# Optimization experiments

Measured on AMD Instinct MI355X. Metric: run time of the kernel, lower is better.

The kernel has to match this reference:

```python
import math
import jax, jax.numpy as jnp
from jax import lax
import numpy as np

D_MODEL = 1024
BATCH = 8
SEQ = 8192
DEPTH = 1

GRID_W = 64
CTX_LEN = 256
DA_HEADS = 8
DA_DH = 64
DA_DV = 2 * DA_DH
Q_BLOCK = 128
GLA_HEADS = 4
GLA_DK = D_MODEL // (2 * GLA_HEADS)
GLA_DV = D_MODEL // GLA_HEADS
GLA_GATE_RANK = 16
GLA_GATE_NORM = 16.0
GLA_CHUNK = 64
D_FF = 4 * D_MODEL
ROPE_THETA = 10000.0
ROPE_AXIS_DIM = DA_DH // 2
N_BRANCH = 2
N_MOD = 6
EPS = 1e-6
IN_WIDTHS = (DA_HEADS * 2 * DA_DH,
             DA_HEADS * 2 * DA_DH,
             DA_HEADS * DA_DV,
             GLA_HEADS * GLA_DK,
             GLA_HEADS * GLA_DK,
             GLA_HEADS * GLA_DV,
             2 * GLA_GATE_RANK,
             GLA_HEADS * GLA_DV,
             N_BRANCH * D_MODEL)
D_IN = sum(IN_WIDTHS)


def rms_norm(x, gain):
    xf = x.astype(jnp.float32)
    y = xf * lax.rsqrt(jnp.mean(xf * xf, axis=-1, keepdims=True) + EPS)
    return (y * gain.astype(jnp.float32)).astype(x.dtype)


def modulate(x, shift, scale):
    return x * (1.0 + scale) + shift


def axial_angles(T):
    rows = T // GRID_W
    r, col = jnp.meshgrid(jnp.arange(rows), jnp.arange(GRID_W), indexing='ij')
    inv = ROPE_THETA ** (-jnp.arange(0, ROPE_AXIS_DIM, 2, dtype=jnp.float32) / ROPE_AXIS_DIM)
    ang_r = r.reshape(-1, 1).astype(jnp.float32) * inv
    ang_c = col.reshape(-1, 1).astype(jnp.float32) * inv
    return ang_r, ang_c


def rotate_half_pairs(x, ang):
    cos = jnp.cos(ang)[:, None, None, :].astype(x.dtype)
    sin = jnp.sin(ang)[:, None, None, :].astype(x.dtype)
    x1, x2 = jnp.split(x, 2, axis=-1)
    return jnp.concatenate([x1 * cos - x2 * sin, x2 * cos + x1 * sin], axis=-1)


def axial_rope(x, ang_r, ang_c):
    return jnp.concatenate([rotate_half_pairs(x[..., :ROPE_AXIS_DIM], ang_r),
                            rotate_half_pairs(x[..., ROPE_AXIS_DIM:], ang_c)], axis=-1)


def diff_attend(q, k, v, lam):
    B, Tq = q.shape[:2]
    nblk = Tq // Q_BLOCK
    qb = q.reshape(B, nblk, Q_BLOCK, DA_HEADS, 2, DA_DH).swapaxes(0, 1)
    scale = DA_DH ** -0.5

    def block(qi):
        s = jnp.einsum('bqhcd,bkhcd->bhcqk', qi, k).astype(jnp.float32) * scale
        p = jax.nn.softmax(s, axis=-1)
        p = p[:, :, 0] - lam * p[:, :, 1]
        return jnp.einsum('bhqk,bkhe->bqhe', p.astype(v.dtype), v)

    o = lax.map(block, qb)
    return o.swapaxes(0, 1).reshape(B, Tq, DA_HEADS, DA_DV)


def gla_chunk_scan(q, k, v, g, state):
    B, H, T, _ = q.shape
    dv = v.shape[-1]
    n = T // GLA_CHUNK

    def chunks(a):
        return jnp.moveaxis(a.astype(jnp.float32).reshape(B, H, n, GLA_CHUNK, a.shape[-1]), 2, 0)

    tri = jnp.tril(jnp.ones((GLA_CHUNK, GLA_CHUNK), dtype=bool))[:, :, None]

    def step(S, inp):
        qc, kc, vc, gc = inp
        b = jnp.cumsum(gc, axis=2)
        o_inter = jnp.einsum('bhik,bhkv->bhiv', qc * jnp.exp(b), S)
        diff = b[:, :, :, None, :] - b[:, :, None, :, :]
        decay = jnp.where(tri, jnp.exp(jnp.where(tri, diff, 0.0)), 0.0)
        A = jnp.einsum('bhik,bhjk,bhijk->bhij', qc, kc, decay)
        o_intra = jnp.einsum('bhij,bhjv->bhiv', A, vc)
        b_last = b[:, :, -1:]
        S = jnp.exp(b_last)[:, :, 0, :, None] * S + jnp.einsum(
            'bhjk,bhjv->bhkv', kc * jnp.exp(b_last - b), vc)
        return S, o_inter + o_intra

    S, o = lax.scan(step, state.astype(jnp.float32), (chunks(q), chunks(k), chunks(v), chunks(g)))
    return jnp.moveaxis(o, 0, 2).reshape(B, H, T, dv), S


def gla_final_state(k, v, g):
    b = jnp.cumsum(g.astype(jnp.float32), axis=2)
    w = jnp.exp(b[:, :, -1:] - b)
    return jnp.einsum('bhtk,bhtv->bhkv', k.astype(jnp.float32) * w, v.astype(jnp.float32))


def flip_t(a):
    return jnp.flip(a, axis=2)


def gla_bidir(q, k, v, g_f, g_b, S_f, S_b):
    o_f, _ = gla_chunk_scan(q, k, v, g_f, S_f)
    o_b, _ = gla_chunk_scan(flip_t(q), flip_t(k), flip_t(v), flip_t(g_b), S_b)
    return o_f + flip_t(o_b)


def project(h, w_in, w_gate_up, b_gate_up):
    B, T = h.shape[:2]
    parts = jnp.split(h @ w_in, np.cumsum(IN_WIDTHS)[:-1].tolist(), axis=-1)
    da_q, da_k, da_v, gq, gk, gv, g_low, g_out, merge = parts
    da_q = da_q.reshape(B, T, DA_HEADS, 2, DA_DH)
    da_k = da_k.reshape(B, T, DA_HEADS, 2, DA_DH)
    da_v = da_v.reshape(B, T, DA_HEADS, DA_DV)

    def heads(a, d):
        return a.reshape(B, T, GLA_HEADS, d).transpose(0, 2, 1, 3)

    gq = heads(gq, GLA_DK) * (GLA_DK ** -0.5)
    gk = heads(gk, GLA_DK)
    gv = heads(gv, GLA_DV)
    gate = jnp.einsum('btzr,zrk->btzk', g_low.reshape(B, T, 2, GLA_GATE_RANK), w_gate_up) + b_gate_up
    gate = jax.nn.log_sigmoid(gate.astype(jnp.float32)) / GLA_GATE_NORM
    g_f = heads(gate[:, :, 0], GLA_DK)
    g_b = heads(gate[:, :, 1], GLA_DK)
    return da_q, da_k, da_v, gq, gk, gv, g_f, g_b, g_out, merge


def finish_and_merge(o_da, o_gla, g_out, merge, p, lam_init):
    B, T = o_da.shape[:2]
    y_da = (rms_norm(o_da, p['da_head_norm']) * (1.0 - lam_init)).reshape(B, T, DA_HEADS * DA_DV)
    o_gla = jnp.swapaxes(o_gla, 1, 2).astype(g_out.dtype)
    y_gla = (rms_norm(o_gla, p['gla_head_norm'])
             * jax.nn.silu(g_out.reshape(B, T, GLA_HEADS, GLA_DV))).reshape(B, T, GLA_HEADS * GLA_DV)
    gates = jax.nn.sigmoid(merge).reshape(B, T, N_BRANCH, D_MODEL)
    y = gates[:, :, 0] * (y_da @ p['w_branch_da']) + gates[:, :, 1] * (y_gla @ p['w_branch_gla'])
    return y @ p['w_out']


def sq_relu_mlp(h, w_ff1, w_ff2):
    return jnp.square(jax.nn.relu(h @ w_ff1)) @ w_ff2


def trunk_layer(x, ctx, mod_lat, mod_ctx, p, layer_idx, update_ctx):
    T = x.shape[1]
    lam_init = 0.8 - 0.6 * math.exp(-0.3 * layer_idx)
    f32 = jnp.float32
    lam = (jnp.exp(jnp.sum(p['lambda_q1'].astype(f32) * p['lambda_k1'].astype(f32)))
           - jnp.exp(jnp.sum(p['lambda_q2'].astype(f32) * p['lambda_k2'].astype(f32))) + lam_init)
    sh1, sc1, gt1, sh2, sc2, gt2 = jnp.split(mod_lat, N_MOD, axis=-1)
    csh1, csc1, cgt1, csh2, csc2, cgt2 = jnp.split(mod_ctx, N_MOD, axis=-1)

    h = modulate(rms_norm(x, p['pre_norm1']), sh1, sc1)
    hc = modulate(rms_norm(ctx, p['pre_norm1']), csh1, csc1)
    da_q, da_k, da_v, gq, gk, gv, g_f, g_b, g_out, merge = project(h, p['w_in'], p['w_gate_up'], p['b_gate_up'])
    cda_q, cda_k, cda_v, cgq, cgk, cgv, cg_f, cg_b, cg_out, cmerge = project(hc, p['w_in'], p['w_gate_up'], p['b_gate_up'])

    ang_r, ang_c = axial_angles(T)
    q_lat = axial_rope(da_q, ang_r, ang_c)
    k_lat = axial_rope(da_k, ang_r, ang_c)
    k_all = jnp.concatenate([k_lat, cda_k], axis=1)
    v_all = jnp.concatenate([da_v, cda_v], axis=1)
    o_da = diff_attend(q_lat, k_all, v_all, lam)

    S_f = gla_final_state(cgk, cgv, cg_f)
    S_b = gla_final_state(flip_t(cgk), flip_t(cgv), flip_t(cg_b))
    o_gla = gla_bidir(gq, gk, gv, g_f, g_b, S_f, S_b)

    y = finish_and_merge(o_da, o_gla, g_out, merge, p, lam_init)
    x_new = x + gt1 * rms_norm(y, p['post_norm1'])

    h2 = modulate(rms_norm(x_new, p['pre_norm2']), sh2, sc2)
    x_new = x_new + gt2 * rms_norm(sq_relu_mlp(h2, p['w_ff1'], p['w_ff2']), p['post_norm2'])

    if update_ctx:
        o_da_c = diff_attend(cda_q, cda_k, cda_v, lam)
        zero_state = jnp.zeros_like(S_f)
        o_gla_c = gla_bidir(cgq, cgk, cgv, cg_f, cg_b, zero_state, zero_state)
        yc = finish_and_merge(o_da_c, o_gla_c, cg_out, cmerge, p, lam_init)
        ctx = ctx + cgt1 * rms_norm(yc, p['post_norm1'])
        hc2 = modulate(rms_norm(ctx, p['pre_norm2']), csh2, csc2)
        ctx = ctx + cgt2 * rms_norm(sq_relu_mlp(hc2, p['w_ff1'], p['w_ff2']), p['post_norm2'])
    return x_new, ctx


def setup_inputs(seed: int = 0) -> dict:
    key = jax.random.key(seed)
    ks = jax.random.split(key, 26)
    D = D_MODEL
    nrm = jax.random.normal
    f32 = jnp.float32

    def gain(k, d):
        return 1.0 + 0.05 * nrm(k, (DEPTH, d), f32)

    return {
        'x': nrm(ks[0], (BATCH, SEQ, D), f32),
        'c': nrm(ks[1], (BATCH, D), f32),
        'ctx': nrm(ks[2], (BATCH, CTX_LEN, D), f32),
        'c_ctx': nrm(ks[3], (D,), f32),
        'w_mod': nrm(ks[4], (DEPTH, D, N_MOD * D), f32) * (0.5 * D ** -0.5),
        'b_mod': 0.01 * nrm(ks[5], (DEPTH, N_MOD * D), f32),
        'pre_norm1': gain(ks[6], D),
        'w_in': nrm(ks[7], (DEPTH, D, D_IN), f32) * D ** -0.5,
        'w_gate_up': nrm(ks[8], (DEPTH, 2, GLA_GATE_RANK, GLA_HEADS * GLA_DK), f32) * GLA_GATE_RANK ** -0.5,
        'b_gate_up': 0.1 * nrm(ks[9], (DEPTH, 2, GLA_HEADS * GLA_DK), f32),
        'lambda_q1': 0.1 * nrm(ks[10], (DEPTH, DA_DH), f32),
        'lambda_k1': 0.1 * nrm(ks[11], (DEPTH, DA_DH), f32),
        'lambda_q2': 0.1 * nrm(ks[12], (DEPTH, DA_DH), f32),
        'lambda_k2': 0.1 * nrm(ks[13], (DEPTH, DA_DH), f32),
        'da_head_norm': gain(ks[14], DA_DV),
        'gla_head_norm': gain(ks[15], GLA_DV),
        'w_branch_da': nrm(ks[16], (DEPTH, DA_HEADS * DA_DV, D), f32) * (DA_HEADS * DA_DV) ** -0.5,
        'w_branch_gla': nrm(ks[17], (DEPTH, GLA_HEADS * GLA_DV, D), f32) * (GLA_HEADS * GLA_DV) ** -0.5,
        'w_out': nrm(ks[18], (DEPTH, D, D), f32) * D ** -0.5,
        'post_norm1': gain(ks[19], D),
        'pre_norm2': gain(ks[20], D),
        'w_ff1': nrm(ks[21], (DEPTH, D, D_FF), f32) * D ** -0.5,
        'w_ff2': nrm(ks[22], (DEPTH, D_FF, D), f32) * D_FF ** -0.5,
        'post_norm2': gain(ks[23], D),
    }


def reference(x, c, ctx, c_ctx, w_mod, b_mod, pre_norm1, w_in, w_gate_up, b_gate_up,
              lambda_q1, lambda_k1, lambda_q2, lambda_k2, da_head_norm, gla_head_norm,
              w_branch_da, w_branch_gla, w_out, post_norm1, pre_norm2, w_ff1, w_ff2, post_norm2):
    for layer in range(DEPTH):
        mod_lat = (jax.nn.silu(c) @ w_mod[layer] + b_mod[layer])[:, None, :]
        mod_ctx = (jax.nn.silu(c_ctx) @ w_mod[layer] + b_mod[layer])[None, None, :]
        p = {
            'pre_norm1': pre_norm1[layer], 'w_in': w_in[layer],
            'w_gate_up': w_gate_up[layer], 'b_gate_up': b_gate_up[layer],
            'lambda_q1': lambda_q1[layer], 'lambda_k1': lambda_k1[layer],
            'lambda_q2': lambda_q2[layer], 'lambda_k2': lambda_k2[layer],
            'da_head_norm': da_head_norm[layer], 'gla_head_norm': gla_head_norm[layer],
            'w_branch_da': w_branch_da[layer], 'w_branch_gla': w_branch_gla[layer],
            'w_out': w_out[layer], 'post_norm1': post_norm1[layer],
            'pre_norm2': pre_norm2[layer], 'w_ff1': w_ff1[layer], 'w_ff2': w_ff2[layer],
            'post_norm2': post_norm2[layer],
        }
        x, ctx = trunk_layer(x, ctx, mod_lat, mod_ctx, p, layer, layer + 1 < DEPTH)
    return x
```

## Files before the change

### kernel.hip

```cpp
#include <hip/hip_runtime.h>
#include <hip/hip_cooperative_groups.h>
#include <cstdio>
namespace cg = cooperative_groups;

typedef unsigned short bf16_t;
typedef short bf16x8 __attribute__((ext_vector_type(8)));
typedef float f32x16 __attribute__((ext_vector_type(16)));
typedef float f32x4 __attribute__((ext_vector_type(4)));
typedef float f32x2 __attribute__((ext_vector_type(2)));
typedef __bf16 bf2_t __attribute__((ext_vector_type(2)));
typedef _Float16 h4_t __attribute__((ext_vector_type(4)));

#define DI __device__ __forceinline__
#define MFMA32(a, b, c) __builtin_amdgcn_mfma_f32_32x32x16_bf16((a), (b), (c), 0, 0, 0)

constexpr int NT = 512;
constexpr int TLAT = 8192, NB = 8, NLAT = 65536, NROW = 67584, TKV = 8448;
constexpr float EPS = 1e-6f;
constexpr size_t MiB = 1048576;
constexpr size_t OFF_WIN = 0;
constexpr size_t OFF_WDA = OFF_WIN + 8448ull * 1024 * 2;
constexpr size_t OFF_WGLA = OFF_WDA + 2 * MiB;
constexpr size_t OFF_WOUT = OFF_WGLA + 2 * MiB;
constexpr size_t OFF_WFF1 = OFF_WOUT + 2 * MiB;
// ... 343 lines not shown
            const float scl = isq ? 0.08838834764831845f : 1.0f;
            bf16_t* dst = (isq ? gq : gk) + (size_t)row * 512 + c;
#pragma unroll
            for (int ni = 0; ni < 4; ++ni) {
                uint2 u; u.x = pk2(v[ni][0] * scl, v[ni][1] * scl); u.y = pk2(v[ni][2] * scl, v[ni][3] * scl);
                *(uint2*)(dst + 16 * ni + 4 * q) = u;
            }
        } else if (cb < 5120) {
        } else if (cb < 6144) {
            if (!lat) return;
            bf16_t* dst = sg + (size_t)row * 1024 + (cb - 5120);
#pragma unroll
            for (int ni = 0; ni < 4; ++ni) {
                float s[4];
#pragma unroll
                for (int j = 0; j < 4; ++j) { const float xx = v[ni][j]; s[j] = xx * sigmoidf_(xx); }
                uint2 u; u.x = pk2(s[0], s[1]); u.y = pk2(s[2], s[3]);
                *(uint2*)(dst + 16 * ni + 4 * q) = u;
            }
        } else if (cb < 8192) {
            if (!lat) return;
            bf16_t* dst = mg + (size_t)row * 2048 + (cb - 6144);
#pragma unroll
            for (int ni = 0; ni < 4; ++ni) {
                uint2 u; u.x = pk2(sigmoidf_(v[ni][0]), sigmoidf_(v[ni][1])); u.y = pk2(sigmoidf_(v[ni][2]), sigmoidf_(v[ni][3]));
                *(uint2*)(dst + 16 * ni + 4 * q) = u;
            }
        } else {
            float* dst = glow + (size_t)row * 32;
#pragma unroll
            for (int ni = 0; ni < 2; ++ni) *(f32x4*)(dst + 16 * ni + 4 * q) = v[ni];
        }
    }
};

struct EpiGate0 {
    bf16_t* mg;
    DI void operator()(int row, int cb, const f32x4 (&v)[4], int q) const {
#pragma unroll
        for (int ni = 0; ni < 4; ++ni) {
            const int col = cb + 16 * ni + 4 * q;
            const uint2 m = *(const uint2*)(mg + (size_t)row * 2048 + col);
            uint2 u; u.x = pk2(v[ni][0] * bflo(m.x), v[ni][1] * bfhi(m.x)); u.y = pk2(v[ni][2] * bflo(m.y), v[ni][3] * bfhi(m.y));
            *(uint2*)(mg + (size_t)row * 2048 + col) = u;
        }
    }
};
struct EpiGate1 {
    bf16_t* Y; const bf16_t* mg;
    DI void operator()(int row, int cb, const f32x4 (&v)[4], int q) const {
#pragma unroll
        for (int ni = 0; ni < 4; ++ni) {
            const int col = cb + 16 * ni + 4 * q;
            const uint2 m = *(const uint2*)(mg + (size_t)row * 2048 + 1024 + col);
            const uint2 pr = *(const uint2*)(mg + (size_t)row * 2048 + col);
            uint2 u; u.x = pk2(bflo(pr.x) + v[ni][0] * bflo(m.x), bfhi(pr.x) + v[ni][1] * bfhi(m.x));
            u.y = pk2(bflo(pr.y) + v[ni][2] * bflo(m.y), bfhi(pr.y) + v[ni][3] * bfhi(m.y));
            *(uint2*)(Y + (size_t)row * 1024 + col) = u;
        }
    }
};
template <int ACT>
struct EpiStore {
    bf16_t* O; int ldo;
    DI void operator()(int row, int cb, const f32x4 (&v)[4], int q) const {
#pragma unroll
        for (int ni = 0; ni < 4; ++ni) {
            float s[4];
#pragma unroll
            for (int j = 0; j < 4; ++j) { float xx = v[ni][j]; if (ACT == 1) { xx = fmaxf(xx, 0.f); xx = xx * xx; } s[j] = xx; }
            uint2 u; u.x = pk2(s[0], s[1]); u.y = pk2(s[2], s[3]);
            *(uint2*)(O + (size_t)row * ldo + cb + 16 * ni + 4 * q) = u;
        }
    }
};

DI float quad_max(float v) { v = fmaxf(v, __shfl_xor(v, 16)); v = fmaxf(v, __shfl_xor(v, 32)); return v; }
DI bf16x8 pack8(const f32x4& a, const f32x4& b) {
    typedef unsigned u32x4 __attribute__((ext_vector_type(4)));
    const u32x4 u = {pk2(a[0], a[1]), pk2(a[2], a[3]), pk2(b[0], b[1]), pk2(b[2], b[3])};
    return __builtin_bit_cast(bf16x8, u);
}

template <bool FAST>
DI void attn_kloop(char* smem, char* sdst, const bf16_t* gk0, const bf16_t* gk1, const bf16_t* gv, int comp, int krow0, int ksw, int l15, int qd,
                   const bf16x8 (&qf)[2][2], f32x4 (&O)[2][8], float (&m)[2], float (&l)[2]) {
#define ATT_STAGE(buf, kt_) do { _Pragma("unroll") for (int jj = 0; jj < 2; ++jj) { \
            GLDS16(gk0 + (size_t)((kt_) * 128 + 64 * jj) * 64, sdst + (buf) * 65536 + jj * 8192); \
            GLDS16(gk1 + (size_t)((kt_) * 128 + 64 * jj) * 64, sdst + (buf) * 65536 + 16384 + jj * 8192); } \
            _Pragma("unroll") for (int jj = 0; jj < 4; ++jj) GLDS16(gv + (size_t)(32 * jj) * TKV + (kt_) * 128, sdst + (buf) * 65536 + 32768 + jj * 8192); } while (0)
#define KFRAG(sub_, t_, kd_) (*(const bf16x8*)(skc + (32 * (sub_) + krow0 + 4 * (t_)) * 128 + (((4 * (kd_) + qd) ^ ksw) << 4)))
#define VFRAG(sub_, dt_) (*(const bf16x8*)(sb + 32768 + (16 * (dt_) + l15) * 256 + (((4 * (sub_) + qd) ^ l15) << 4)))
    ATT_STAGE(0, 0);
    asm volatile("s_waitcnt vmcnt(0)" ::: "memory");
    __syncthreads();
    f32x4 sinit[2];
#pragma unroll
    for (int qt = 0; qt < 2; ++qt) { const float v0 = FAST ? -m[qt] : 0.f; sinit[qt] = (f32x4){v0, v0, v0, v0}; }
    constexpr int NKT = TKV / 128;
    for (int kt = 0; kt < NKT; ++kt) {
        const int cur = kt & 1;
        if (kt + 1 < NKT) ATT_STAGE(cur ^ 1, kt + 1);
        const char* sb = smem + cur * 65536;
        const char* skc = sb + comp * 16384;
        if (FAST) {
            bf16x8 kf[2][2];
#pragma unroll
            for (int t = 0; t < 2; ++t)
#pragma unroll
                for (int kd = 0; kd < 2; ++kd) kf[t][kd] = KFRAG(0, t, kd);
            f32x4 Sn[2][2];
#pragma unroll
            for (int qt = 0; qt < 2; ++qt)
#pragma unroll
                for (int t = 0; t < 2; ++t) { Sn[qt][t] = MFMA16(kf[t][0], qf[qt][0], sinit[qt]); Sn[qt][t] = MFMA16(kf[t][1], qf[qt][1], Sn[qt][t]); }
#pragma unroll
            for (int sub = 0; sub < 4; ++sub) {
                f32x4 Sc[2][2];
#pragma unroll
                for (int qt = 0; qt < 2; ++qt)
#pragma unroll
                    for (int t = 0; t < 2; ++t) Sc[qt][t] = Sn[qt][t];
                bf16x8 va[4], vb[4];
#pragma unroll
                for (int dt = 0; dt < 4; ++dt) va[dt] = VFRAG(sub, dt);
                if (sub < 3) {
#pragma unroll
                    for (int t = 0; t < 2; ++t)
#pragma unroll
                        for (int kd = 0; kd < 2; ++kd) kf[t][kd] = KFRAG(sub + 1, t, kd);
                }
                __builtin_amdgcn_sched_barrier(0);
                bf16x8 pb[2];
#pragma unroll
                for (int qt = 0; qt < 2; ++qt) {
                    f32x4 p0, p1;
#pragma unroll
                    for (int i = 0; i < 4; ++i) { p0[i] = __builtin_amdgcn_exp2f(Sc[qt][0][i]); p1[i] = __builtin_amdgcn_exp2f(Sc[qt][1][i]); l[qt] += p0[i] + p1[i]; }
                    pb[qt] = pack8(p0, p1);
                }
#pragma unroll
                for (int dt = 0; dt < 4; ++dt) vb[dt] = VFRAG(sub, 4 + dt);
                __builtin_amdgcn_sched_barrier(0);
#pragma unroll
                for (int dt = 0; dt < 4; ++dt) {
                    O[0][dt] = MFMA16(va[dt], pb[0], O[0][dt]);
                    O[1][dt] = MFMA16(va[dt], pb[1], O[1][dt]);
                    if (sub < 3) Sn[dt >> 1][dt & 1] = MFMA16(kf[dt & 1][0], qf[dt >> 1][0], sinit[dt >> 1]);
                }
#pragma unroll
                for (int dt = 0; dt < 4; ++dt) {
                    O[0][4 + dt] = MFMA16(vb[dt], pb[0], O[0][4 + dt]);
                    O[1][4 + dt] = MFMA16(vb[dt], pb[1], O[1][4 + dt]);
                    if (sub < 3) Sn[dt >> 1][dt & 1] = MFMA16(kf[dt & 1][1], qf[dt >> 1][1], Sn[dt >> 1][dt & 1]);
                }
            }
        } else {
#pragma unroll 1
            for (int sub = 0; sub < 4; ++sub) {
                f32x4 S[2][2];
#pragma unroll
                for (int qt = 0; qt < 2; ++qt)
#pragma unroll
                    for (int t = 0; t < 2; ++t) { S[qt][t] = MFMA16(KFRAG(sub, t, 0), qf[qt][0], sinit[qt]); S[qt][t] = MFMA16(KFRAG(sub, t, 1), qf[qt][1], S[qt][t]); }
                bf16x8 pb[2];
#pragma unroll
                for (int qt = 0; qt < 2; ++qt) {
                    float mt = fmaxf(fmaxf(fmaxf(S[qt][0][0], S[qt][0][1]), fmaxf(S[qt][0][2], S[qt][0][3])), fmaxf(fmaxf(S[qt][1][0], S[qt][1][1]), fmaxf(S[qt][1][2], S[qt][1][3])));
                    mt = quad_max(mt);
                    if (mt > m[qt]) {
                        const float al = __builtin_amdgcn_exp2f(m[qt] - mt);
                        l[qt] *= al;
#pragma unroll
                        for (int dt = 0; dt < 8; ++dt) O[qt][dt] *= al;
                        m[qt] = mt;
                    }
                    f32x4 p0, p1;
#pragma unroll
                    for (int i = 0; i < 4; ++i) { p0[i] = __builtin_amdgcn_exp2f(S[qt][0][i] - m[qt]); p1[i] = __builtin_amdgcn_exp2f(S[qt][1][i] - m[qt]); l[qt] += p0[i] + p1[i]; }
                    pb[qt] = pack8(p0, p1);
                }
#pragma unroll
                for (int dt = 0; dt < 8; ++dt) {
                    const bf16x8 vf = VFRAG(sub, dt);
                    O[0][dt] = MFMA16(vf, pb[0], O[0][dt]);
                    O[1][dt] = MFMA16(vf, pb[1], O[1][dt]);
                }
            }
        }
        asm volatile("s_waitcnt vmcnt(0)" ::: "memory");
        __syncthreads();
    }
#undef ATT_STAGE
#undef KFRAG
#undef VFRAG
}

DI void phase_attn(const Params& p, char* smem) {
    const int tid = get_tid(), lane = tid & 63, w = tid >> 6, l15 = lane & 15, qd = lane >> 4;
    const int g = w >> 1, comp = w & 1;
    const bf16_t* Q = (const bf16_t*)(p.ws + R_Q);
    const bf16_t* Kk = (const bf16_t*)(p.ws + R_K);
    const bf16_t* Vt = (const bf16_t*)(p.ws + R_VT);
    const float* kmax = (const float*)(p.ws + OFF_KMAX);
    bf16_t* YDA = (bf16_t*)(p.ws + R_H);
    float d1 = 0.f, d2 = 0.f;
    for (int i = 0; i < 64; ++i) { d1 += p.lq1[i] * p.lk1[i]; d2 += p.lq2[i] * p.lk2[i]; }
    const float lam = __expf(d1) - __expf(d2) + 0.2f;
    const int krs = 8 * w + (lane >> 3), kcs = (lane & 7) ^ (((lane >> 4) & 1) | ((w & 3) << 1));
    const int vrs = 4 * w + (lane >> 4), vcs = (lane & 15) ^ ((4 * w + (lane >> 4)) & 15);
    const int krow0 = 8 * (l15 >> 2) + (l15 & 3);
    const int ksw = ((l15 >> 1) & 1) | (((l15 >> 2) & 3) << 1);
    float* xbuf = (float*)smem + g * 4096;
    char* sdst = smem + w * 1024;
    for (int id = blockIdx.x; id < 4096; id += gridDim.x) {
        const int x = id & 7, j = id >> 3, bh = (j >> 6) * 8 + x, qti = j & 63;
        const int b = bh >> 3, h = bh & 7;
        bf16x8 qf[2][2];
        float mb[2];
        const float kb = sqrtf(kmax[(bh * 2 + comp) * 2] + kmax[(bh * 2 + comp) * 2 + 1]);
#pragma unroll
        for (int qt = 0; qt < 2; ++qt) {
            const bf16_t* qp = Q + ((size_t)(bh * 2 + comp) * TLAT + qti * 128 + g * 32 + 16 * qt + l15) * 64 + qd * 8;
            qf[qt][0] = *(const bf16x8*)qp; qf[qt][1] = *(const bf16x8*)(qp + 32);
            float qn = 0.f;
#pragma unroll
            for (int kd = 0; kd < 2; ++kd)
#pragma unroll
                for (int e = 0; e < 8; ++e) { const float qv = __uint_as_float(((unsigned)(unsigned short)qf[qt][kd][e]) << 16); qn += qv * qv; }
            qn = quad_sum(qn);
            mb[qt] = sqrtf(qn) * kb * 1.01f + 1e-3f;
        }
        const bf16_t* gk0 = Kk + ((size_t)(bh * 2 + 0) * TKV + krs) * 64 + kcs * 8;
        const bf16_t* gk1 = gk0 + (size_t)TKV * 64;
        const bf16_t* gv = Vt + ((size_t)bh * 128 + vrs) * TKV + vcs * 8;
        f32x4 O[2][8];
#pragma unroll
        for (int qt = 0; qt < 2; ++qt)
#pragma unroll
            for (int d = 0; d < 8; ++d) O[qt][d] = (f32x4){0.f, 0.f, 0.f, 0.f};
        float m[2], l[2] = {0.f, 0.f};
        const int slow = __syncthreads_or(!(mb[0] <= 60.0f && mb[1] <= 60.0f));
        if (!slow) { m[0] = mb[0]; m[1] = mb[1]; attn_kloop<true>(smem, sdst, gk0, gk1, gv, comp, krow0, ksw, l15, qd, qf, O, m, l); }
        else { m[0] = -INFINITY; m[1] = -INFINITY; attn_kloop<false>(smem, sdst, gk0, gk1, gv, comp, krow0, ksw, l15, qd, qf, O, m, l); }
        l[0] = quad_sum(l[0]); l[1] = quad_sum(l[1]);
        if (comp == 1) {
#pragma unroll
            for (int qt = 0; qt < 2; ++qt) {
                const float i1 = lam / l[qt];
#pragma unroll
                for (int d = 0; d < 8; ++d)
#pragma unroll
                    for (int i = 0; i < 4; ++i) xbuf[((qt * 8 + d) * 4 + i) * 64 + lane] = O[qt][d][i] * i1;
            }
        }
        __syncthreads();
        if (comp == 0) {
#pragma unroll
            for (int qt = 0; qt < 2; ++qt) {
                const float i0 = 1.0f / l[qt];
                float ss = 0.f;
#pragma unroll
                for (int d = 0; d < 8; ++d)
#pragma unroll
                    for (int i = 0; i < 4; ++i) { const float o = O[qt][d][i] * i0 - xbuf[((qt * 8 + d) * 4 + i) * 64 + lane]; O[qt][d][i] = o; ss += o * o; }
                ss = quad_sum(ss);
                const float rs = rsqrtf(ss * (1.0f / 128.0f) + EPS) * 0.8f;
                const int t = qti * 128 + g * 32 + 16 * qt + l15;
                bf16_t* dst = YDA + ((size_t)b * TLAT + t) * 1024 + h * 128;
#pragma unroll
                for (int d = 0; d < 8; ++d) {
                    const int dv = 16 * d + 4 * qd;
                    const f32x4 hn = *(const f32x4*)(p.da_hn + dv);
                    uint2 u; u.x = pk2(O[qt][d][0] * rs * hn.x, O[qt][d][1] * rs * hn.y); u.y = pk2(O[qt][d][2] * rs * hn.z, O[qt][d][3] * rs * hn.w);
                    *(uint2*)(dst + dv) = u;
                }
            }
        }
    }
}

DI void phase_gate(const Params& p, char* smem) {
    const int tid = get_tid();
    const float* glow = (const float*)(p.ws + OFF_GLOW);
    float* sg = (float*)smem;
    float wf[16], wb[16];
#pragma unroll
    for (int r = 0; r < 16; ++r) { wf[r] = p.w_gate_up[(size_t)r * 512 + tid]; wb[r] = p.w_gate_up[(size_t)(16 + r) * 512 + tid]; }
    const float biasf = p.b_gate_up[tid], biasb = p.b_gate_up[512 + tid];
    _Float16* BF = (_Float16*)(p.ws + R_BF);
    _Float16* BB = (_Float16*)(p.ws + R_BB);
    for (int ch = blockIdx.x; ch < 1056; ch += gridDim.x) {
        __syncthreads();
        *(f32x4*)(sg + tid * 4) = *(const f32x4*)(glow + (size_t)ch * 2048 + tid * 4);
        __syncthreads();
        float run = 0.f;
#pragma unroll 4
        for (int i = 0; i < 64; ++i) {
            const float* gl = sg + i * 32;
            float a = biasf;
#pragma unroll
            for (int r = 0; r < 16; ++r) a = fmaf(gl[r], wf[r], a);
            const float ls = fminf(a, 0.f) - __logf(1.0f + __expf(-fabsf(a)));
            run += ls * (1.0f / 16.0f);
            BF[(size_t)(ch * 64 + i) * 512 + tid] = (_Float16)run;
        }
        run = 0.f;
#pragma unroll 4
        for (int i = 63; i >= 0; --i) {
            const float* gl = sg + i * 32 + 16;
            float a = biasb;
#pragma unroll
            for (int r = 0; r < 16; ++r) a = fmaf(gl[r], wb[r], a);
            const float ls = fminf(a, 0.f) - __logf(1.0f + __expf(-fabsf(a)));
            run += ls * (1.0f / 16.0f);
            BB[(size_t)(ch * 64 + i) * 512 + tid] = (_Float16)run;
        }
    }
}

struct GlaRegs { uint2 k[2][2], q[2][2], bb[2][2], bl[2][2]; uint4 v[4]; };

DI void phase_gla(const Params& p, char* smem) {
    const int tid = get_tid(), lane = tid & 63, w = tid >> 6, l31 = lane & 31, hh = lane >> 5;
    const int unit = blockIdx.x, dir = unit & 1, bh = unit >> 1, b = bh >> 2, h = bh & 3;
    const bf16_t* gq = (const bf16_t*)(p.ws + R_GQ);
    const bf16_t* gk = (const bf16_t*)(p.ws + R_GK);
    const bf16_t* gvT = (const bf16_t*)(p.ws + R_GVT) + (size_t)bh * 256 * TKV;
    const _Float16* B16 = (const _Float16*)(p.ws + (dir ? R_BB : R_BF));
    bf16_t* Oo = (bf16_t*)(p.ws + (dir ? R_OB : R_OF));
    char* sQt = smem;
    char* sKt = smem + 16384;
    char* sKh = smem + 32768;
    char* sVT = smem + 49152;
    char* sA = smem + 81920;
    float* sD = (float*)(smem + 90112);
    f32x16 S[4];
#pragma unroll
    for (int k = 0; k < 4; ++k)
#pragma unroll
        for (int e = 0; e < 16; ++e) S[k][e] = 0.f;
    const int sw = (l31 >> 1) & 7;
    GlaRegs R;
    auto chunk_info = [&](int step, int& rowbase, int& tcol, bool& emit) {
        if (step < 4) { const int cc = dir ? 3 - step : step; rowbase = NLAT + b * 256 + cc * 64; tcol = TLAT + cc * 64; emit = false; }
        else { const int cc = dir ? 127 - (step - 4) : step - 4; rowbase = b * TLAT + cc * 64; tcol = cc * 64; emit = true; }
    };
    auto load_chunk = [&](int step) {
        int rowbase, tcol; bool emit; chunk_info(step, rowbase, tcol, emit);
        const int rl = rowbase + (dir ? 0 : 63);
#pragma unroll
        for (int i = 0; i < 2; ++i) {
            const int item = tid + NT * i, tok = item >> 4, c = item & 15, d0 = 16 * (c >> 1) + 4 * (c & 1);
            const size_t ro = (size_t)(rowbase + tok) * 512 + h * 128 + d0;
            R.k[i][0] = *(const uint2*)(gk + ro); R.k[i][1] = *(const uint2*)(gk + ro + 8);
            if (emit) { R.q[i][0] = *(const uint2*)(gq + ro); R.q[i][1] = *(const uint2*)(gq + ro + 8); }
            else { R.q[i][0] = make_uint2(0, 0); R.q[i][1] = make_uint2(0, 0); }
            R.bb[i][0] = *(const uint2*)(B16 + ro); R.bb[i][1] = *(const uint2*)(B16 + ro + 8);
            const size_t rlo = (size_t)rl * 512 + h * 128 + d0;
            R.bl[i][0] = *(const uint2*)(B16 + rlo); R.bl[i][1] = *(const uint2*)(B16 + rlo + 8);
        }
#pragma unroll
        for (int i = 0; i < 4; ++i) R.v[i] = *(const uint4*)(gvT + (size_t)((tid >> 3) + 64 * i) * TKV + tcol + (tid & 7) * 8);
    };
    auto stage_chunk = [&]() {
#pragma unroll
        for (int i = 0; i < 2; ++i) {
            const int item = tid + NT * i, tok = item >> 4, c = item & 15, d0 = 16 * (c >> 1) + 4 * (c & 1);
            float qo[8], ko[8];
#pragma unroll
            for (int g = 0; g < 2; ++g) {
                const h4_t bv = __builtin_bit_cast(h4_t, R.bb[i][g]), lv = __builtin_bit_cast(h4_t, R.bl[i][g]);
                const float kk[4] = {bflo(R.k[i][g].x), bfhi(R.k[i][g].x), bflo(R.k[i][g].y), bfhi(R.k[i][g].y)};
                const float qq[4] = {bflo(R.q[i][g].x), bfhi(R.q[i][g].x), bflo(R.q[i][g].y), bfhi(R.q[i][g].y)};
#pragma unroll
                for (int j = 0; j < 4; ++j) {
                    const float bb = (float)bv[j], bl = (float)lv[j];
                    qo[4 * g + j] = qq[j] * __expf(bb);
                    ko[4 * g + j] = kk[j] * __expf(-bb);
                    const float kh = kk[j] * __expf(bl - bb);
                    const int dk = d0 + 8 * g + j;
                    *(bf16_t*)(sKh + dk * 128 + ((((tok >> 3) ^ ((dk >> 1) & 7))) << 4) + (tok & 7) * 2) = bf1(kh);
                    if (tok == 0) sD[dk] = __expf(bl);
                }
            }
            const int po = tok * 256 + ((c ^ (tok & 15)) << 4);
            uint4 uq, uk;
            uq.x = pk2(qo[0], qo[1]); uq.y = pk2(qo[2], qo[3]); uq.z = pk2(qo[4], qo[5]); uq.w = pk2(qo[6], qo[7]);
            uk.x = pk2(ko[0], ko[1]); uk.y = pk2(ko[2], ko[3]); uk.z = pk2(ko[4], ko[5]); uk.w = pk2(ko[6], ko[7]);
            *(uint4*)(sQt + po) = uq; *(uint4*)(sKt + po) = uk;
        }
#pragma unroll
        for (int i = 0; i < 4; ++i) {
            const int row = (tid >> 3) + 64 * i, scn = tid & 7;
            *(uint4*)(sVT + row * 128 + ((scn ^ ((row >> 1) & 7)) << 4)) = R.v[i];
        }
    };
    load_chunk(0);
    for (int step = 0; step < 132; ++step) {
        int rowbase, tcol; bool emit; chunk_info(step, rowbase, tcol, emit);
        stage_chunk();
        __syncthreads();
        if (step + 1 < 132) load_chunk(step + 1);
        const int dvb = 32 * w;
        if (emit) {
            if (w < 4) {
                const int ti = w >> 1, tj = w & 1;
                f32x16 a;
#pragma unroll
                for (int e = 0; e < 16; ++e) a[e] = 0.f;
                const bool dead = dir ? (tj < ti) : (tj > ti);
                if (!dead) {
#pragma unroll
                    for (int ks = 0; ks < 8; ++ks) {
                        const int ri = 32 * ti + l31, rj = 32 * tj + l31, c = 2 * ks + hh;
                        const bf16x8 af = *(const bf16x8*)(sQt + ri * 256 + ((c ^ (ri & 15)) << 4));
                        const bf16x8 bf = *(const bf16x8*)(sKt + rj * 256 + ((c ^ (rj & 15)) << 4));
                        a = MFMA32(af, bf, a);
                    }
                }
                const int jj = 32 * tj + l31;
#pragma unroll
                for (int e = 0; e < 16; ++e) {
                    const int ii = 32 * ti + (e & 3) + 8 * (e >> 2) + 4 * hh;
                    const bool keep = dir ? (jj >= ii) : (jj <= ii);
                    *(bf16_t*)(sA + ii * 128 + ((((jj >> 3) ^ ((ii >> 1) & 7))) << 4) + (jj & 7) * 2) = bf1(keep ? a[e] : 0.f);
                }
            }
            f32x16 o[2];
#pragma unroll
            for (int mt = 0; mt < 2; ++mt)
#pragma unroll
                for (int e = 0; e < 16; ++e) o[mt][e] = 0.f;
#pragma unroll
            for (int kt = 0; kt < 4; ++kt)
#pragma unroll
                for (int s = 0; s < 2; ++s) {
                    typedef unsigned u32x4 __attribute__((ext_vector_type(4)));
                    u32x4 pu = {pk2(S[kt][8 * s], S[kt][8 * s + 1]), pk2(S[kt][8 * s + 2], S[kt][8 * s + 3]), pk2(S[kt][8 * s + 4], S[kt][8 * s + 5]), pk2(S[kt][8 * s + 6], S[kt][8 * s + 7])};
                    const bf16x8 sf = __builtin_bit_cast(bf16x8, pu);
#pragma unroll
                    for (int mt = 0; mt < 2; ++mt) {
                        const int ri = 32 * mt + l31, c = 4 * kt + 2 * s + hh;
                        const bf16x8 af = *(const bf16x8*)(sQt + ri * 256 + ((c ^ (ri & 15)) << 4));
                        o[mt] = MFMA32(af, sf, o[mt]);
                    }
                }
            __syncthreads();
#pragma unroll
            for (int s2 = 0; s2 < 4; ++s2) {
                const int c = 2 * s2 + hh;
                const bf16x8 vf = *(const bf16x8*)(sVT + (dvb + l31) * 128 + ((c ^ sw) << 4));
#pragma unroll
                for (int mt = 0; mt < 2; ++mt) {
                    const bf16x8 af = *(const bf16x8*)(sA + (32 * mt + l31) * 128 + ((c ^ sw) << 4));
                    o[mt] = MFMA32(af, vf, o[mt]);
                }
            }
            bf16_t* od = Oo + (size_t)rowbase * 1024 + h * 256 + dvb + l31;
#pragma unroll
            for (int mt = 0; mt < 2; ++mt)
#pragma unroll
                for (int e = 0; e < 16; ++e) od[(size_t)(32 * mt + (e & 3) + 8 * (e >> 2) + 4 * hh) * 1024] = bf1(o[mt][e]);
        }
#pragma unroll
        for (int kt = 0; kt < 4; ++kt)
#pragma unroll
            for (int g4 = 0; g4 < 4; ++g4) {
                const f32x4 dd = *(const f32x4*)(sD + 32 * kt + 8 * g4 + 4 * hh);
#pragma unroll
                for (int jq = 0; jq < 4; ++jq) S[kt][4 * g4 + jq] *= dd[jq];
            }
#pragma unroll
        for (int s2 = 0; s2 < 4; ++s2) {
            const int c = 2 * s2 + hh;
            const bf16x8 vf = *(const bf16x8*)(sVT + (dvb + l31) * 128 + ((c ^ sw) << 4));
#pragma unroll
            for (int kt = 0; kt < 4; ++kt) {
                const bf16x8 af = *(const bf16x8*)(sKh + (32 * kt + l31) * 128 + ((c ^ sw) << 4));
                S[kt] = MFMA32(af, vf, S[kt]);
            }
        }
        __syncthreads();
    }
}

DI void phase_combine(const Params& p, int panel) {
    const int tid = get_tid(), lane = tid & 63, w = tid >> 6;
    const bf16_t* OF = (const bf16_t*)(p.ws + R_OF);
    const bf16_t* OB = (const bf16_t*)(p.ws + R_OB);
    const bf16_t* SG = (const bf16_t*)(p.ws + R_SG);
    bf16_t* Y = (bf16_t*)(p.ws + R_YGLA);
    for (int row = panel * 256 + w; row < panel * 256 + 256; row += 8) {
        const size_t o = (size_t)row * 1024 + lane * 16;
        const uint4 a0 = *(const uint4*)(OF + o), a1 = *(const uint4*)(OF + o + 8);
        const uint4 b0 = *(const uint4*)(OB + o), b1 = *(const uint4*)(OB + o + 8);
        const uint4 g0 = *(const uint4*)(SG + o), g1 = *(const uint4*)(SG + o + 8);
        const unsigned au[8] = {a0.x, a0.y, a0.z, a0.w, a1.x, a1.y, a1.z, a1.w};
        const unsigned bu[8] = {b0.x, b0.y, b0.z, b0.w, b1.x, b1.y, b1.z, b1.w};
        const unsigned gu[8] = {g0.x, g0.y, g0.z, g0.w, g1.x, g1.y, g1.z, g1.w};
        float v[16]; float ss = 0.f;
#pragma unroll
        for (int e = 0; e < 8; ++e) { v[2 * e] = bflo(au[e]) + bflo(bu[e]); v[2 * e + 1] = bfhi(au[e]) + bfhi(bu[e]); ss += v[2 * e] * v[2 * e] + v[2 * e + 1] * v[2 * e + 1]; }
#pragma unroll
        for (int of = 8; of >= 1; of >>= 1) ss += __shfl_xor(ss, of);
        const float rs = rsqrtf(ss * (1.0f / 256.0f) + EPS);
        const float* gn = p.gla_hn + ((lane * 16) & 255);
        unsigned ou[8];
#pragma unroll
        for (int e = 0; e < 8; ++e) ou[e] = pk2(v[2 * e] * rs * gn[2 * e] * bflo(gu[e]), v[2 * e + 1] * rs * gn[2 * e + 1] * bfhi(gu[e]));
        *(uint4*)(Y + o) = make_uint4(ou[0], ou[1], ou[2], ou[3]);
        *(uint4*)(Y + o + 8) = make_uint4(ou[4], ou[5], ou[6], ou[7]);
    }
}

template <int MODE>
DI void phase_rows(const Params& p, char* smem, int panel) {
    float* md = (float*)smem;
    const int tid = get_tid(), lane = tid & 63, w = tid >> 6;
    const bf16_t* Yin = (const bf16_t*)(p.ws + (MODE == 0 ? R_Y2 : R_Y3));
    bf16_t* H2 = (bf16_t*)(p.ws + R_H2);
    const float* pn = MODE == 0 ? p.post_norm1 : p.post_norm2;
    for (int tile = panel; tile == panel; ++tile) {
        const int r = tile >> 5;
        __syncthreads();
        if (MODE == 0) { load_mod(p, r, 2, md); load_mod(p, r, 3, md + 1024); load_mod(p, r, 4, md + 2048); }
        else load_mod(p, r, 5, md);
        __syncthreads();
        for (int i = 0; i < 32; ++i) {
            const int row = tile * 256 + w * 32 + i;
            float y[16]; float ss = 0.f;
#pragma unroll
            for (int j = 0; j < 4; ++j) {
                const uint2 u = *(const uint2*)(Yin + (size_t)row * 1024 + lane * 4 + 256 * j);
                y[4 * j] = bflo(u.x); y[4 * j + 1] = bfhi(u.x); y[4 * j + 2] = bflo(u.y); y[4 * j + 3] = bfhi(u.y);
                ss += y[4 * j] * y[4 * j] + y[4 * j + 1] * y[4 * j + 1] + y[4 * j + 2] * y[4 * j + 2] + y[4 * j + 3] * y[4 * j + 3];
            }
            ss = wave_sum(ss);
            const float rs = rsqrtf(ss * (1.0f / 1024.0f) + EPS);
            float xn[16]; float s2 = 0.f;
#pragma unroll
            for (int j = 0; j < 4; ++j) {
                const int col = lane * 4 + 256 * j;
                const float* xs = (MODE == 0 ? p.x : (const float*)p.out) + (size_t)row * 1024 + col;
                const f32x4 xv = *(const f32x4*)xs, g = *(const f32x4*)(pn + col), gt = *(const f32x4*)(md + col);
#pragma unroll
                for (int e = 0; e < 4; ++e) { xn[4 * j + e] = xv[e] + gt[e] * (y[4 * j + e] * rs * g[e]); s2 += xn[4 * j + e] * xn[4 * j + e]; }
                f32x4 ov = {xn[4 * j], xn[4 * j + 1], xn[4 * j + 2], xn[4 * j + 3]};
                *(f32x4*)(p.out + (size_t)row * 1024 + col) = ov;
            }
            if (MODE == 0) {
                s2 = wave_sum(s2);
                const float rs2 = rsqrtf(s2 * (1.0f / 1024.0f) + EPS);
#pragma unroll
                for (int j = 0; j < 4; ++j) {
                    const int col = lane * 4 + 256 * j;
                    const f32x4 g = *(const f32x4*)(p.pre_norm2 + col), sh = *(const f32x4*)(md + 1024 + col), sc = *(const f32x4*)(md + 2048 + col);
                    float o[4];
#pragma unroll
                    for (int e = 0; e < 4; ++e) o[e] = xn[4 * j + e] * rs2 * g[e] * (1.f + sc[e]) + sh[e];
                    uint2 u; u.x = pk2(o[0], o[1]); u.y = pk2(o[2], o[3]);
                    *(uint2*)(H2 + (size_t)row * 1024 + col) = u;
                }
            }
        }
    }
}

DI void gsync(unsigned* bar, unsigned k) {
    __syncthreads();
    const unsigned epoch = k * gridDim.x;
    if (threadIdx.x == 0) {
        __threadfence();
        atomicAdd(bar, 1u);
        while (__hip_atomic_load(bar, __ATOMIC_RELAXED, __HIP_MEMORY_SCOPE_AGENT) < epoch) __builtin_amdgcn_s_sleep(1);
        __threadfence();
    }
    __syncthreads();
}

__global__ void __launch_bounds__(NT) fwd_megakernel(Params p) {
    __shared__ __attribute__((aligned(16))) char smem[131072];
    cg::grid_group grid = cg::this_grid();
    char* ws = p.ws;
    unsigned* bar = (unsigned*)(ws + OFF_BAR);
    phase_prep(p, smem);
    grid.sync();
    phase_h(p, smem);
    gsync(bar, 1u);
    {
        EpiIn e; e.Q = (bf16_t*)(ws + R_Q); e.Kk = (bf16_t*)(ws + R_K); e.Vt = (bf16_t*)(ws + R_VT); e.gq = (bf16_t*)(ws + R_GQ); e.gk = (bf16_t*)(ws + R_GK);
        e.gvT = (bf16_t*)(ws + R_GVT); e.sg = (bf16_t*)(ws + R_SG); e.mg = (bf16_t*)p.out; e.glow = (float*)(ws + OFF_GLOW); e.rope = (const float*)(ws + OFF_ROPE); e.kmax = (float*)(ws + OFF_KMAX);
        gemm_phase_ex<true>((const bf16_t*)(ws + R_H), 1024, (const bf16_t*)(ws + OFF_WIN), 1024, 1024, 264, 33, smem, e, blockIdx.x, gridDim.x);
    }
    gsync(bar, 2u);
    phase_attn(p, smem);
    gsync(bar, 3u);
    phase_gate(p, smem);
    gsync(bar, 4u);
    if (blockIdx.x < 64) phase_gla(p, smem);
    else {
        EpiGate0 e0; e0.mg = (bf16_t*)p.out;
        gemm_phase_ex<false>((const bf16_t*)(ws + R_H), 1024, (const bf16_t*)(ws + OFF_WDA), 1024, 1024, 256, 4, smem, e0, blockIdx.x - 64, gridDim.x - 64);
        const long gsz2 = (long)(gridDim.x - 64) * NT, gtid2 = (long)(blockIdx.x - 64) * NT + get_tid();
        repack<0>(p.w_bgla, 1024, 1024, (bf16_t*)(ws + OFF_WGLA), 1024, gtid2, gsz2);
        repack<0>(p.w_out, 1024, 1024, (bf16_t*)(ws + OFF_WOUT), 1024, gtid2, gsz2);
        repack<0>(p.w_ff1, 1024, 4096, (bf16_t*)(ws + OFF_WFF1), 4096, gtid2, gsz2);
        repack<0>(p.w_ff2, 4096, 1024, (bf16_t*)(ws + OFF_WFF2), 1024, gtid2, gsz2);
    }
    gsync(bar, 5u);
    for (int panel = blockIdx.x; panel < 256; panel += gridDim.x) phase_combine(p, panel);
    gsync(bar, 6u);
    for (int panel = blockIdx.x; panel < 256; panel += gridDim.x) {
        { EpiGate1 e1; e1.Y = (bf16_t*)(ws + R_Y); e1.mg = (const bf16_t*)p.out;
          gemm_panel((const bf16_t*)(ws + R_YGLA), 1024, (const bf16_t*)(ws + OFF_WGLA), 1024, 1024, panel, 4, smem, e1); }
        __syncthreads();
        { EpiStore<0> e; e.O = (bf16_t*)(ws + R_Y2); e.ldo = 1024;
          gemm_panel((const bf16_t*)(ws + R_Y), 1024, (const bf16_t*)(ws + OFF_WOUT), 1024, 1024, panel, 4, smem, e); }
        __syncthreads();
        phase_rows<0>(p, smem, panel);
        __syncthreads();
        { EpiStore<1> e; e.O = (bf16_t*)(ws + R_U); e.ldo = 4096;
          gemm_panel((const bf16_t*)(ws + R_H2), 1024, (const bf16_t*)(ws + OFF_WFF1), 1024, 1024, panel, 16, smem, e); }
        __syncthreads();
        { EpiStore<0> e; e.O = (bf16_t*)(ws + R_Y3); e.ldo = 1024;
          gemm_panel((const bf16_t*)(ws + R_U), 4096, (const bf16_t*)(ws + OFF_WFF2), 4096, 4096, panel, 4, smem, e); }
        __syncthreads();
        phase_rows<1>(p, smem, panel);
        __syncthreads();
    }
}

extern "C" void kernel_launch(void* const* d_in, const int* in_sizes, int n_in, void* d_out, int out_size, void* d_ws, size_t ws_size, hipStream_t stream) {
    static int grid_blocks = 0;
    if (!grid_blocks) {
        int dev = 0, cus = 0, per_cu = 0;
        hipGetDevice(&dev);
        hipDeviceGetAttribute(&cus, hipDeviceAttributeMultiprocessorCount, dev);
        hipOccupancyMaxActiveBlocksPerMultiprocessor(&per_cu, fwd_megakernel, NT, 0);
        if (per_cu < 1) per_cu = 1;
        grid_blocks = cus * per_cu;
        if (grid_blocks > 256) grid_blocks = 256;
    }
    Params p{};
    const float* const* in = (const float* const*)d_in;
    p.x = in[0]; p.c = in[1]; p.ctx = in[2]; p.c_ctx = in[3]; p.w_mod = in[4]; p.b_mod = in[5]; p.pre_norm1 = in[6]; p.w_in = in[7];
    p.w_gate_up = in[8]; p.b_gate_up = in[9]; p.lq1 = in[10]; p.lk1 = in[11]; p.lq2 = in[12]; p.lk2 = in[13]; p.da_hn = in[14]; p.gla_hn = in[15];
    p.w_bda = in[16]; p.w_bgla = in[17]; p.w_out = in[18]; p.post_norm1 = in[19]; p.pre_norm2 = in[20]; p.w_ff1 = in[21]; p.w_ff2 = in[22]; p.post_norm2 = in[23];
    p.out = (float*)d_out; p.ws = (char*)d_ws;
    hipMemsetAsync((char*)d_ws + OFF_BAR, 0, 256, stream);
    void* args[] = {&p};
    hipError_t e = hipLaunchCooperativeKernel((void*)fwd_megakernel, dim3(grid_blocks), dim3(NT), args, 0, stream);
    if (e != hipSuccess) fprintf(stderr, "cooperative launch failed: %s (grid %d)\n", hipGetErrorString(e), grid_blocks);
}
```

Measured before the change: 8.282 ms.

## Split GLA value dimension across two blocks and specialize warps for intra-chunk scores

The GLA scan now runs on 128 blocks instead of 64. Each (batch, head, direction) unit splits its 256-wide value dimension into two 128-wide halves, so each block carries half the state and half the V loads. Within a block, warps 4-7 compute the intra-chunk attention matrix while warps 0-3 compute the inter-chunk output and update the state, replacing the previous layout where all warps did both. The log-decay cumsum is rescaled to base 2 so exp2 can replace expf. The cost is duplicated Q/K/decay staging in both halves, and fewer blocks are left for the concurrent gate GEMM and weight repacking.

```diff
diff --git a/kernel.hip b/kernel.hip
--- a/kernel.hip
+++ b/kernel.hip
@@ -669,7 +669,7 @@
 #pragma unroll
             for (int r = 0; r < 16; ++r) a = fmaf(gl[r], wf[r], a);
             const float ls = fminf(a, 0.f) - __logf(1.0f + __expf(-fabsf(a)));
-            run += ls * (1.0f / 16.0f);
+            run += ls * (1.4426950408889634f / 16.0f);
             BF[(size_t)(ch * 64 + i) * 512 + tid] = (_Float16)run;
         }
         run = 0.f;
@@ -680,20 +680,20 @@
 #pragma unroll
             for (int r = 0; r < 16; ++r) a = fmaf(gl[r], wb[r], a);
             const float ls = fminf(a, 0.f) - __logf(1.0f + __expf(-fabsf(a)));
-            run += ls * (1.0f / 16.0f);
+            run += ls * (1.4426950408889634f / 16.0f);
             BB[(size_t)(ch * 64 + i) * 512 + tid] = (_Float16)run;
         }
     }
 }
 
-struct GlaRegs { uint2 k[2][2], q[2][2], bb[2][2], bl[2][2]; uint4 v[4]; };
+struct GlaRegs { uint2 k[2][2], q[2][2], bb[2][2], bl[2][2]; uint4 v[2]; };
 
 DI void phase_gla(const Params& p, char* smem) {
     const int tid = get_tid(), lane = tid & 63, w = tid >> 6, l31 = lane & 31, hh = lane >> 5;
-    const int unit = blockIdx.x, dir = unit & 1, bh = unit >> 1, b = bh >> 2, h = bh & 3;
+    const int unit = blockIdx.x, dir = unit & 1, dvh = (unit >> 1) & 1, bh = unit >> 2, b = bh >> 2, h = bh & 3;
     const bf16_t* gq = (const bf16_t*)(p.ws + R_GQ);
     const bf16_t* gk = (const bf16_t*)(p.ws + R_GK);
-    const bf16_t* gvT = (const bf16_t*)(p.ws + R_GVT) + (size_t)bh * 256 * TKV;
+    const bf16_t* gvT = (const bf16_t*)(p.ws + R_GVT) + (size_t)(bh * 256 + dvh * 128) * TKV;
     const _Float16* B16 = (const _Float16*)(p.ws + (dir ? R_BB : R_BF));
     bf16_t* Oo = (bf16_t*)(p.ws + (dir ? R_OB : R_OF));
     char* sQt = smem;
@@ -728,7 +728,7 @@
             R.bl[i][0] = *(const uint2*)(B16 + rlo); R.bl[i][1] = *(const uint2*)(B16 + rlo + 8);
         }
 #pragma unroll
-        for (int i = 0; i < 4; ++i) R.v[i] = *(const uint4*)(gvT + (size_t)((tid >> 3) + 64 * i) * TKV + tcol + (tid & 7) * 8);
+        for (int i = 0; i < 2; ++i) R.v[i] = *(const uint4*)(gvT + (size_t)((tid >> 3) + 64 * i) * TKV + tcol + (tid & 7) * 8);
     };
     auto stage_chunk = [&]() {
 #pragma unroll
@@ -743,12 +743,11 @@
 #pragma unroll
                 for (int j = 0; j < 4; ++j) {
                     const float bb = (float)bv[j], bl = (float)lv[j];
-                    qo[4 * g + j] = qq[j] * __expf(bb);
-                    ko[4 * g + j] = kk[j] * __expf(-bb);
-                    const float kh = kk[j] * __expf(bl - bb);
+                    qo[4 * g + j] = qq[j] * __builtin_amdgcn_exp2f(bb);
+                    ko[4 * g + j] = kk[j] * __builtin_amdgcn_exp2f(-bb);
+                    const float kh = kk[j] * __builtin_amdgcn_exp2f(bl - bb);
                     const int dk = d0 + 8 * g + j;
                     *(bf16_t*)(sKh + dk * 128 + ((((tok >> 3) ^ ((dk >> 1) & 7))) << 4) + (tok & 7) * 2) = bf1(kh);
-                    if (tok == 0) sD[dk] = __expf(bl);
                 }
             }
             const int po = tok * 256 + ((c ^ (tok & 15)) << 4);
@@ -758,9 +757,18 @@
             *(uint4*)(sQt + po) = uq; *(uint4*)(sKt + po) = uk;
         }
 #pragma unroll
-        for (int i = 0; i < 4; ++i) {
+        for (int i = 0; i < 2; ++i) {
             const int row = (tid >> 3) + 64 * i, scn = tid & 7;
             *(uint4*)(sVT + row * 128 + ((scn ^ ((row >> 1) & 7)) << 4)) = R.v[i];
+        }
+        if (tid < 16) {
+            const int d0 = 16 * (tid >> 1) + 4 * (tid & 1);
+#pragma unroll
+            for (int g = 0; g < 2; ++g) {
+                const h4_t lv = __builtin_bit_cast(h4_t, R.bl[0][g]);
+#pragma unroll
+                for (int j = 0; j < 4; ++j) sD[d0 + 8 * g + j] = __builtin_amdgcn_exp2f((float)lv[j]);
+            }
         }
     };
     load_chunk(0);
@@ -769,10 +777,11 @@
         stage_chunk();
         __syncthreads();
         if (step + 1 < 132) load_chunk(step + 1);
-        const int dvb = 32 * w;
+        const int dvb = 32 * (w & 3);
+        f32x16 o[2];
         if (emit) {
-            if (w < 4) {
-                const int ti = w >> 1, tj = w & 1;
+            if (w >= 4) {
+                const int ti = (w - 4) >> 1, tj = (w - 4) & 1;
                 f32x16 a;
 #pragma unroll
                 for (int e = 0; e < 16; ++e) a[e] = 0.f;
@@ -793,8 +802,7 @@
                     const bool keep = dir ? (jj >= ii) : (jj <= ii);
                     *(bf16_t*)(sA + ii * 128 + ((((jj >> 3) ^ ((ii >> 1) & 7))) << 4) + (jj & 7) * 2) = bf1(keep ? a[e] : 0.f);
                 }
-            }
-            f32x16 o[2];
+            } else {
 #pragma unroll
             for (int mt = 0; mt < 2; ++mt)
 #pragma unroll
@@ -813,7 +821,9 @@
                         o[mt] = MFMA32(af, sf, o[mt]);
                     }
                 }
+            }
             __syncthreads();
+            if (w < 4) {
 #pragma unroll
             for (int s2 = 0; s2 < 4; ++s2) {
                 const int c = 2 * s2 + hh;
@@ -824,12 +834,14 @@
                     o[mt] = MFMA32(af, vf, o[mt]);
                 }
             }
-            bf16_t* od = Oo + (size_t)rowbase * 1024 + h * 256 + dvb + l31;
+            bf16_t* od = Oo + (size_t)rowbase * 1024 + h * 256 + dvh * 128 + dvb + l31;
 #pragma unroll
             for (int mt = 0; mt < 2; ++mt)
 #pragma unroll
                 for (int e = 0; e < 16; ++e) od[(size_t)(32 * mt + (e & 3) + 8 * (e >> 2) + 4 * hh) * 1024] = bf1(o[mt][e]);
-        }
+            }
+        }
+        if (w < 4) {
 #pragma unroll
         for (int kt = 0; kt < 4; ++kt)
 #pragma unroll
@@ -847,6 +859,7 @@
                 const bf16x8 af = *(const bf16x8*)(sKh + (32 * kt + l31) * 128 + ((c ^ sw) << 4));
                 S[kt] = MFMA32(af, vf, S[kt]);
             }
+        }
         }
         __syncthreads();
     }
@@ -965,11 +978,11 @@
     gsync(bar, 3u);
     phase_gate(p, smem);
     gsync(bar, 4u);
-    if (blockIdx.x < 64) phase_gla(p, smem);
+    if (blockIdx.x < 128) phase_gla(p, smem);
     else {
         EpiGate0 e0; e0.mg = (bf16_t*)p.out;
-        gemm_phase_ex<false>((const bf16_t*)(ws + R_H), 1024, (const bf16_t*)(ws + OFF_WDA), 1024, 1024, 256, 4, smem, e0, blockIdx.x - 64, gridDim.x - 64);
-        const long gsz2 = (long)(gridDim.x - 64) * NT, gtid2 = (long)(blockIdx.x - 64) * NT + get_tid();
+        gemm_phase_ex<false>((const bf16_t*)(ws + R_H), 1024, (const bf16_t*)(ws + OFF_WDA), 1024, 1024, 256, 4, smem, e0, blockIdx.x - 128, gridDim.x - 128);
+        const long gsz2 = (long)(gridDim.x - 128) * NT, gtid2 = (long)(blockIdx.x - 128) * NT + get_tid();
         repack<0>(p.w_bgla, 1024, 1024, (bf16_t*)(ws + OFF_WGLA), 1024, gtid2, gsz2);
         repack<0>(p.w_out, 1024, 1024, (bf16_t*)(ws + OFF_WOUT), 1024, gtid2, gsz2);
         repack<0>(p.w_ff1, 1024, 4096, (bf16_t*)(ws + OFF_WFF1), 4096, gtid2, gsz2);
```

After: 8.227 ms. No clear change (-0.7%).
